# Performance work log

Hardware: AMD Instinct MI355X
Metric: run time of the kernel (lower is better)

## Reference

```python
import jax, jax.numpy as jnp
from jax import lax


D_MODEL = 2048
BATCH = 8
SEQ = 4096
DEPTH = 2

D_MIX = D_MODEL
ATT_GROUPS = ((128, 1), (512, 4), (2048, 16))
N_ATT_GROUPS = len(ATT_GROUPS)
ATT_WIDTH = D_MIX // 4
ATT_HEAD_DIM = 64
ATT_HEADS = ATT_WIDTH // ATT_HEAD_DIM
ATT_QKV = N_ATT_GROUPS * ATT_WIDTH
ROT_DIM = ATT_HEAD_DIM // 4
ROPE_THETA = 500000.0
ATT_BLOCK = 128
SGU_WIDTH = D_MIX // 4
SGU_GROUPS = 4
SGU_GROUP_DIM = SGU_WIDTH // SGU_GROUPS
SGU_CHUNK = 128
MLSTM_WIDTH = D_MIX - ATT_WIDTH - SGU_WIDTH
MLSTM_HEADS = 4
MLSTM_HEAD_DIM = MLSTM_WIDTH // MLSTM_HEADS
MLSTM_CHUNK = 128
CONV_WIDTH = 4
LN_EPS = 1e-5

SPLIT_SIZES = (
    ATT_QKV, ATT_QKV, ATT_QKV, ATT_WIDTH,
    SGU_WIDTH, SGU_WIDTH, SGU_WIDTH,
    MLSTM_WIDTH, MLSTM_WIDTH, MLSTM_WIDTH,
    MLSTM_WIDTH, MLSTM_WIDTH,
    MLSTM_HEADS, MLSTM_HEADS,
)
D_IN = sum(SPLIT_SIZES)


F32 = jnp.float32


def split_columns(z):
    idx, acc = [], 0
    for s in SPLIT_SIZES[:-1]:
        acc += s
        idx.append(acc)
    return jnp.split(z, idx, axis=-1)


def layer_norm(x, g, b):
    xf = x.astype(F32)
    mu = xf.mean(-1, keepdims=True)
    var = jnp.square(xf - mu).mean(-1, keepdims=True)
    return ((xf - mu) * lax.rsqrt(var + LN_EPS) * g + b).astype(x.dtype)


def head_norm(h, g):
    B, S, _ = h.shape
    hh = h.reshape(B, S, MLSTM_HEADS, MLSTM_HEAD_DIM)
    mu = hh.mean(-1, keepdims=True)
    var = jnp.square(hh - mu).mean(-1, keepdims=True)
    return ((hh - mu) * lax.rsqrt(var + LN_EPS)).reshape(B, S, MLSTM_WIDTH) * g


def rope_tables(positions):
    half = ROT_DIM // 2
    inv_freq = ROPE_THETA ** (-jnp.arange(half, dtype=F32) * 2.0 / ROT_DIM)
    ang = positions.astype(F32)[..., None] * inv_freq
    return jnp.cos(ang)[:, :, None, :], jnp.sin(ang)[:, :, None, :]


def apply_partial_rope(t, cos, sin):
    half = ROT_DIM // 2
    tr = t[..., :ROT_DIM].astype(F32)
    t1, t2 = tr[..., :half], tr[..., half:]
    rot = jnp.concatenate([t1 * cos - t2 * sin, t2 * cos + t1 * sin], axis=-1)
    return jnp.concatenate([rot.astype(t.dtype), t[..., ROT_DIM:]], axis=-1)


def dilated_window_attention(q, k, v, window, dilation):
    B, S, H, hd = q.shape
    reach = window // dilation
    L = S // dilation
    nb = -(-L // ATT_BLOCK)
    Lp = nb * ATT_BLOCK

    def to_sub(t):
        t = t.astype(F32).reshape(B, L, dilation, H, hd).transpose(0, 2, 3, 1, 4)
        t = jnp.pad(t, ((0, 0), (0, 0), (0, 0), (0, Lp - L), (0, 0)))
        return t.reshape(B, dilation, H, nb, ATT_BLOCK, hd)

    def with_prev(t):
        prev = jnp.pad(t, ((0, 0), (0, 0), (0, 0), (1, 0), (0, 0), (0, 0)))[:, :, :, :-1]
        return jnp.concatenate([prev, t], axis=4)

    qb, kb, vb = to_sub(q), to_sub(k), to_sub(v)
    kw, vw = with_prev(kb), with_prev(vb)
    s = jnp.einsum('bdhnqc,bdhnkc->bdhnqk', qb, kw) * (hd ** -0.5)
    qi = jnp.arange(ATT_BLOCK)[:, None] + ATT_BLOCK
    ki = jnp.arange(2 * ATT_BLOCK)[None, :]
    dist = qi - ki
    band = (dist >= 0) & (dist <= reach)
    blk_ids = jnp.arange(nb)[:, None, None]
    valid = band[None] & ((blk_ids > 0) | (ki >= ATT_BLOCK)[None])
    s = jnp.where(valid, s, -jnp.inf)
    m = s.max(-1, keepdims=True)
    p = jnp.exp(s - m)
    l = p.sum(-1, keepdims=True)
    o = jnp.einsum('bdhnqk,bdhnkc->bdhnqc', p, vw) / l
    lse = (m + jnp.log(l))[..., 0]
    o = o.reshape(B, dilation, H, Lp, hd)[:, :, :, :L].transpose(0, 3, 1, 2, 4).reshape(B, S, H, hd)
    lse = lse.reshape(B, dilation, H, Lp)[..., :L].transpose(0, 3, 1, 2).reshape(B, S, H)
    return o, lse


def spatial_gating(u, v, ln_g, ln_b, w_s, b_s):
    B, S, _ = v.shape
    v = layer_norm(v, ln_g, ln_b)
    nc = S // SGU_CHUNK
    vc = v.reshape(B, nc, SGU_CHUNK, SGU_GROUPS, SGU_GROUP_DIM)
    w = w_s * jnp.tril(jnp.ones((SGU_CHUNK, SGU_CHUNK), dtype=w_s.dtype))
    mixed = jnp.einsum('gts,bcsgk->bctgk', w, vc) + b_s.T[None, None, :, :, None]
    return u * mixed.reshape(B, S, SGU_WIDTH)


def causal_depthwise_conv(x, w, b):
    y = lax.conv_general_dilated(
        x, w[:, None, :], window_strides=(1,), padding=[(CONV_WIDTH - 1, 0)],
        dimension_numbers=('NWC', 'WIO', 'NWC'), feature_group_count=x.shape[-1])
    return y + b


def mlstm_chunkwise(q, k, v, ig, lf):
    B, H, S, d = q.shape
    L = MLSTM_CHUNK
    nc = S // L

    def chunks(t):
        return jnp.moveaxis(t.reshape(B, H, nc, L, *t.shape[3:]), 2, 0)

    xs = (chunks(q), chunks(k), chunks(v), chunks(ig), chunks(lf))
    causal = jnp.tril(jnp.ones((L, L), dtype=bool))

    def step(carry, inp):
        C, n, m = carry
        qc, kc, vc, ic, fc = inp
        b = jnp.cumsum(fc, axis=-1)
        g = b[..., -1]
        D = jnp.where(causal, b[..., :, None] - b[..., None, :] + ic[..., None, :], -jnp.inf)
        m_inter = b + m[..., None]
        m_t = jnp.maximum(D.max(-1), m_inter)
        inter = jnp.exp(m_inter - m_t)
        sc = jnp.einsum('bhtd,bhsd->bhts', qc, kc) * jnp.exp(D - m_t[..., None])
        num = jnp.einsum('bhts,bhsd->bhtd', sc, vc) + inter[..., None] * jnp.einsum('bhtk,bhkv->bhtv', qc, C)
        den = sc.sum(-1) + inter * jnp.einsum('bhtk,bhk->bht', qc, n)
        h = num / jnp.maximum(jnp.abs(den), jnp.exp(-m_t))[..., None]
        a = g[..., None] - b + ic
        m_new = jnp.maximum(g + m, a.max(-1))
        decay = jnp.exp(g + m - m_new)
        wts = jnp.exp(a - m_new[..., None])
        C = decay[..., None, None] * C + jnp.einsum('bhs,bhsk,bhsv->bhkv', wts, kc, vc)
        n = decay[..., None] * n + jnp.einsum('bhs,bhsk->bhk', wts, kc)
        return (C, n, m_new), h

    init = (jnp.zeros((B, H, d, d), F32), jnp.zeros((B, H, d), F32), jnp.full((B, H), -jnp.inf, F32))
    _, hs = lax.scan(step, init, xs)
    return jnp.moveaxis(hs, 0, 2).reshape(B, H, S, d)


def mixer_sublayer(x, cos, sin, w_in, sgu_ln_g, sgu_ln_b, w_spatial, b_spatial,
                   conv_w, conv_b, b_igate, b_fgate, head_norm_g, w_out):
    B, S, _ = x.shape
    (aq, ak, av, ag, su, sv, sg, mq, mk, mv, mo, mg, mi, mf) = split_columns(x @ w_in)

    nh = N_ATT_GROUPS * ATT_HEADS
    aq = apply_partial_rope(aq.reshape(B, S, nh, ATT_HEAD_DIM), cos, sin)
    ak = apply_partial_rope(ak.reshape(B, S, nh, ATT_HEAD_DIM), cos, sin)
    av = av.reshape(B, S, nh, ATT_HEAD_DIM)
    outs, lses = [], []
    for gi, (window, dilation) in enumerate(ATT_GROUPS):
        hs = slice(gi * ATT_HEADS, (gi + 1) * ATT_HEADS)
        o, lse = dilated_window_attention(aq[:, :, hs], ak[:, :, hs], av[:, :, hs], window, dilation)
        outs.append(o)
        lses.append(lse)
    wts = jax.nn.softmax(jnp.stack(lses), axis=0)
    att = jnp.einsum('gbsh,gbshc->bshc', wts, jnp.stack(outs)).reshape(B, S, ATT_WIDTH).astype(x.dtype)

    sgu = spatial_gating(jax.nn.gelu(su, approximate=False), jax.nn.gelu(sv, approximate=False),
                         sgu_ln_g, sgu_ln_b, w_spatial, b_spatial)

    qk = jax.nn.silu(causal_depthwise_conv(jnp.concatenate([mq, mk], axis=-1), conv_w, conv_b))
    mq, mk = jnp.split(qk, 2, axis=-1)

    def heads(t):
        return t.astype(F32).reshape(B, S, MLSTM_HEADS, MLSTM_HEAD_DIM).transpose(0, 2, 1, 3)

    ig = (mi.astype(F32) + b_igate).transpose(0, 2, 1)
    lf = jax.nn.log_sigmoid(mf.astype(F32) + b_fgate).transpose(0, 2, 1)
    h = mlstm_chunkwise(heads(mq), heads(mk) * (MLSTM_HEAD_DIM ** -0.5), heads(mv), ig, lf)
    h = h.transpose(0, 2, 1, 3).reshape(B, S, MLSTM_WIDTH) * jax.nn.sigmoid(mo.astype(F32))
    ml = head_norm(h, head_norm_g).astype(x.dtype)

    mix = jnp.concatenate([att * jax.nn.silu(ag), sgu * jax.nn.silu(sg), ml * jax.nn.silu(mg)], axis=-1)
    return (mix @ w_out).astype(x.dtype)


def setup_inputs(seed: int = 0) -> dict:
    key = jax.random.key(seed)
    ks = jax.random.split(key, 16)
    beta = (8.0 * DEPTH) ** -0.25
    x = jax.random.normal(ks[0], (BATCH, SEQ, D_MODEL), F32)
    positions = jnp.broadcast_to(jnp.arange(SEQ, dtype=jnp.int32)[None, :], (BATCH, SEQ))
    w_in = jax.random.normal(ks[1], (DEPTH, D_MODEL, D_IN), F32) * D_MODEL ** -0.5
    sgu_ln_g = 1.0 + 0.1 * jax.random.normal(ks[2], (DEPTH, SGU_WIDTH), F32)
    sgu_ln_b = 0.1 * jax.random.normal(ks[3], (DEPTH, SGU_WIDTH), F32)
    w_spatial = jax.random.normal(ks[4], (DEPTH, SGU_GROUPS, SGU_CHUNK, SGU_CHUNK), F32) * SGU_CHUNK ** -0.5
    b_spatial = 1.0 + 0.1 * jax.random.normal(ks[5], (DEPTH, SGU_GROUPS, SGU_CHUNK), F32)
    conv_w = jax.random.normal(ks[6], (DEPTH, CONV_WIDTH, 2 * MLSTM_WIDTH), F32) * CONV_WIDTH ** -0.5
    conv_b = 0.01 * jax.random.normal(ks[7], (DEPTH, 2 * MLSTM_WIDTH), F32)
    b_igate = 0.1 * jax.random.normal(ks[8], (DEPTH, MLSTM_HEADS), F32)
    b_fgate = jnp.linspace(3.0, 6.0, MLSTM_HEADS, dtype=F32)[None, :] + 0.1 * jax.random.normal(ks[9], (DEPTH, MLSTM_HEADS), F32)
    head_norm_g = 1.0 + 0.1 * jax.random.normal(ks[10], (DEPTH, MLSTM_WIDTH), F32)
    w_out = jax.random.normal(ks[11], (DEPTH, D_MIX, D_MODEL), F32) * (D_MIX ** -0.5) * beta
    ln_g = 1.0 + 0.1 * jax.random.normal(ks[12], (DEPTH, D_MODEL), F32)
    ln_b = 0.1 * jax.random.normal(ks[13], (DEPTH, D_MODEL), F32)
    return {'x': x, 'positions': positions, 'w_in': w_in, 'sgu_ln_g': sgu_ln_g, 'sgu_ln_b': sgu_ln_b,
            'w_spatial': w_spatial, 'b_spatial': b_spatial, 'conv_w': conv_w, 'conv_b': conv_b,
            'b_igate': b_igate, 'b_fgate': b_fgate, 'head_norm_g': head_norm_g, 'w_out': w_out,
            'ln_g': ln_g, 'ln_b': ln_b}


def reference(x, positions, w_in, sgu_ln_g, sgu_ln_b, w_spatial, b_spatial, conv_w, conv_b,
              b_igate, b_fgate, head_norm_g, w_out, ln_g, ln_b):
    alpha = (2.0 * DEPTH) ** 0.25
    cos, sin = rope_tables(positions)
    for l in range(DEPTH):
        y = mixer_sublayer(x, cos, sin, w_in[l], sgu_ln_g[l], sgu_ln_b[l], w_spatial[l], b_spatial[l],
                           conv_w[l], conv_b[l], b_igate[l], b_fgate[l], head_norm_g[l], w_out[l])
        x = layer_norm(alpha * x + y, ln_g[l], ln_b[l])
    return x
```

## Files before the change

### kernel.hip

```cpp
#include <hip/hip_runtime.h>
#include <hip/hip_cooperative_groups.h>
#include <cstdio>
#include <cstdint>
namespace cg = cooperative_groups;
namespace pg8 {
#define PG8_LAS __attribute__((address_space(3)))
typedef unsigned short bf16_t;
typedef short bf16x8 __attribute__((ext_vector_type(8)));
typedef float f32x4 __attribute__((ext_vector_type(4)));
typedef unsigned u32x4 __attribute__((ext_vector_type(4)));
constexpr int BM = 256, BK = 64, HALF = 128, HTB = HALF * BK * 2  , STAGE_BYTES = 8 * HTB, NXCD = 8, WGM = 8;

__host__ __device__ __forceinline__ int lds_byte(int r, int c) { const int st = (r >> 4) * 2 + (c >> 5), rr = r & 15, cc = c & 31, ob = rr * 64 + cc * 2; return st * 1024 + (ob ^ (((ob >> 9) & 1) << 5)); }
__host__ __device__ __forceinline__ void stage_rc(int b, int& R, int& C) { const int st = b / 1024, sb = b % 1024, swz = sb ^ (((sb >> 9) & 1) << 5); R = (st >> 1) * 16 + swz / 64; C = (st & 1) * 32 + (swz % 64) / 2; }
__host__ __device__ __forceinline__ int perm32(int rho) { const int n = rho >> 4, i = rho & 15; return 8 * (i >> 2) + 4 * n + (i & 3); }

struct Unit { int pm, pn; };
struct Gemm { const bf16_t* A; const bf16_t* Bt; int M, N, K; };

struct StaticOrder {
    int nM, nN, nwg, G, c;
    __host__ __device__ void init(int M, int N, int G_, int c_) { nM = M / BM; nN = N / BM; nwg = nM * nN; G = G_; c = c_; }
    __host__ __device__ bool next(int i, Unit& u) const {
        const long L = (long)i * G + c; if (L >= nwg) return false;
// ... 184 lines not shown
constexpr int NB = 8, SEQ = 4096, M = NB * SEQ, D = 2048, DIN = 11784, NZ = 11776, DEPTH = 2;
constexpr int Z_AQ = 0, Z_AK = 1536, Z_AV = 3072, Z_AG = 4608, Z_SU = 5120, Z_SV = 5632, Z_SG = 6144, Z_MQ = 6656, Z_MK = 7680, Z_MV = 8704, Z_MO = 9728, Z_MG = 10752;
constexpr size_t MiB = 1u << 20;
constexpr size_t WIN_BYTES = (size_t)NZ * D * 2, WOUT_BYTES = (size_t)D * D * 2;
constexpr size_t WS_WIN = 1 * MiB, WS_WOUT = WS_WIN + 2 * WIN_BYTES, WS_GATES = WS_WOUT + 2 * WOUT_BYTES, WS_LSE = WS_GATES + (size_t)M * 8 * 4;
constexpr size_t WS_XB = 114 * MiB, WS_Z = WS_XB + (size_t)M * D * 2, WS_END = WS_Z + (size_t)M * NZ * 2;
static_assert(WS_LSE + (size_t)M * 24 * 4 <= WS_XB, "ws map");
constexpr int LDS_BYTES = 159744;
constexpr float LN_EPS = 1e-5f;

typedef unsigned short bf16;
typedef short bf16x8 __attribute__((ext_vector_type(8)));
typedef float f32x4 __attribute__((ext_vector_type(4)));
typedef unsigned u32x4 __attribute__((ext_vector_type(4)));
typedef unsigned u32x2 __attribute__((ext_vector_type(2)));
typedef short s16x4 __attribute__((ext_vector_type(4)));
#define LAS __attribute__((address_space(3)))

struct Args {
    const float* x; const int* pos; const float* w_in; const float* sgu_ln_g; const float* sgu_ln_b; const float* w_spatial; const float* b_spatial;
    const float* conv_w; const float* conv_b; const float* b_igate; const float* b_fgate; const float* head_norm_g; const float* w_out; const float* ln_g; const float* ln_b;
    float* out; unsigned char* ws;
};

__device__ __forceinline__ float bflo(unsigned w) { return __builtin_bit_cast(float, w << 16); }
__device__ __forceinline__ float bfhi(unsigned w) { return __builtin_bit_cast(float, w & 0xffff0000u); }
__device__ __forceinline__ float bf1(bf16 u) { return __builtin_bit_cast(float, (unsigned)u << 16); }
typedef float f32x2_t __attribute__((ext_vector_type(2)));
typedef __bf16 bf16x2_t __attribute__((ext_vector_type(2)));
__device__ __forceinline__ unsigned pk2(float lo, float hi) { const f32x2_t v = {lo, hi}; return __builtin_bit_cast(unsigned, __builtin_convertvector(v, bf16x2_t)); }
__device__ __forceinline__ unsigned f2bf(float f) { return pk2(f, 0.f) & 0xffffu; }
#define UNPACK8(v, f) do { f[0] = bflo(v.x); f[1] = bfhi(v.x); f[2] = bflo(v.y); f[3] = bfhi(v.y); f[4] = bflo(v.z); f[5] = bfhi(v.z); f[6] = bflo(v.w); f[7] = bfhi(v.w); } while (0)
#define PACK8(f) ((u32x4){pk2(f[0], f[1]), pk2(f[2], f[3]), pk2(f[4], f[5]), pk2(f[6], f[7])})
__device__ __forceinline__ float silu_f(float y) { return y / (1.f + __expf(-y)); }
__device__ __forceinline__ float sigmoid_f(float y) { return 1.f / (1.f + __expf(-y)); }
__device__ __forceinline__ float gelu_f(float v) {
    const float av = fabsf(v), t = __builtin_amdgcn_rcpf(av * 0.2316418882f + 1.0f);
    float q = t * 0.5307027145f + (-0.7265760135f); q = q * t + 0.7107068705f; q = q * t + (-0.142248368f); q = q * t + 0.127414796f; q = q * t;
    const float e = __builtin_amdgcn_exp2f((v * v) * (-0.72134752044f));
    const float m = v * (q * e);
    return v < 0.f ? m : v - m;
}
__device__ __forceinline__ f32x4 mfma16(bf16x8 a, bf16x8 b, f32x4 c) { return __builtin_amdgcn_mfma_f32_16x16x32_bf16(a, b, c, 0, 0, 0); }
__device__ __forceinline__ bf16x8 frag_kc(const LAS bf16* base, int ld, int r0, int k0, int lane) {
    return *(const LAS bf16x8*)(base + (r0 + (lane & 15)) * ld + k0 + 8 * (lane >> 4));
}
__device__ __forceinline__ s16x4 tr_rd(const LAS bf16* p) { return __builtin_bit_cast(s16x4, __builtin_amdgcn_ds_read_tr16_b64_v4i16((LAS s16x4*)p)); }
__device__ __forceinline__ bf16x8 frag_ks(const LAS bf16* base, int ld, int k0, int r0, int lane) {
    const int g = lane >> 4, q = (lane & 15) >> 2, p = lane & 3;
    const LAS bf16* a = base + (k0 + 8 * g + q) * ld + r0 + 4 * p;
    const s16x4 lo = tr_rd(a), hi = tr_rd(a + 4 * ld);
    return (bf16x8){lo[0], lo[1], lo[2], lo[3], hi[0], hi[1], hi[2], hi[3]};
}
__device__ __forceinline__ float wave_sum(float v) {
#pragma unroll
    for (int o = 1; o < 64; o <<= 1) v += __shfl_xor(v, o);
    return v;
}
__device__ __forceinline__ float sum16(float v) { v += __shfl_xor(v, 1); v += __shfl_xor(v, 2); v += __shfl_xor(v, 4); v += __shfl_xor(v, 8); return v; }
__device__ __forceinline__ float max16(float v) { v = fmaxf(v, __shfl_xor(v, 1)); v = fmaxf(v, __shfl_xor(v, 2)); v = fmaxf(v, __shfl_xor(v, 4)); v = fmaxf(v, __shfl_xor(v, 8)); return v; }
#define LDS_WAIT() asm volatile("s_waitcnt lgkmcnt(0)" ::: "memory")
#define OPQ(x) asm volatile("" : "+s"(x))
typedef const Args __attribute__((address_space(4)))* KArgs;
__device__ __forceinline__ Args load_args(KArgs p) {
#if defined(__HIP_DEVICE_COMPILE__)
    asm volatile("" : "+s"(p)); return *p;
#else
    return Args{};
// ... 81 lines not shown
        UNPACK8(rows[3 + t], cur);
#pragma unroll
        for (int e = 0; e < 8; ++e) { const float sv = bb[e] + w0[e] * x3[e] + w1[e] * x2[e] + w2[e] * x1[e] + w3[e] * cur[e]; y[e] = silu_f(sv) * sc; x3[e] = x2[e]; x2[e] = x1[e]; x1[e] = cur[e]; }
        *(u32x4*)(Q + (size_t)(r0 + t) * 2048 + c0) = PACK8(y);
    }
}

constexpr int SGU_VLD = 520;
__device__ __forceinline__ void sgu_unit(KArgs kp, int l, int u, LAS unsigned char* lds, bool dry = false) {
    const Args A = load_args(kp);
    unsigned char* ws = A.ws; OPQ(ws); OPQ(l);
    const int tid = opq_tid(), lane = tid & 63, w = tid >> 6;
    bf16* Z = (bf16*)(ws + WS_Z);
    LAS bf16* VN = (LAS bf16*)lds;
    const size_t t0 = (size_t)u * 128;
    {
        u32x4 raw[16];
#pragma unroll
        for (int tt = 0; tt < 16; ++tt) raw[tt] = *(const u32x4*)(Z + (t0 + 16 * w + tt) * NZ + Z_SV + 8 * lane);
#pragma unroll
        for (int tt = 0; tt < 16; ++tt) *(LAS u32x4*)(VN + (16 * w + tt) * SGU_VLD + 8 * lane) = raw[tt];
        float g8[8], b8[8];
#pragma unroll
        for (int e = 0; e < 8; ++e) { g8[e] = A.sgu_ln_g[l * 512 + 8 * lane + e]; b8[e] = A.sgu_ln_b[l * 512 + 8 * lane + e]; }
#pragma unroll 1
        for (int tt = 0; tt < 16; ++tt) { const int t = 16 * w + tt;
            const u32x4 rv = *(const LAS u32x4*)(VN + t * SGU_VLD + 8 * lane); float f[8]; UNPACK8(rv, f);
            float sm = 0.f;
#pragma unroll
            for (int e = 0; e < 8; ++e) { f[e] = gelu_f(f[e]); sm += f[e]; }
            const float mean = wave_sum(sm) * (1.f / 512.f); float q = 0.f;
#pragma unroll
            for (int e = 0; e < 8; ++e) { f[e] -= mean; q += f[e] * f[e]; }
            const float rstd = rsqrtf(wave_sum(q) * (1.f / 512.f) + LN_EPS);
#pragma unroll
            for (int e = 0; e < 8; ++e) f[e] = f[e] * rstd * g8[e] + b8[e];
            *(LAS u32x4*)(VN + t * SGU_VLD + 8 * lane) = PACK8(f);
        }
    }
    __syncthreads();
    const int fr = lane & 15, fq = lane >> 4, trow = 16 * w + fr;
    bf16* zr = Z + (t0 + trow) * NZ;
#pragma unroll 1
    for (int g = 0; g < 4; ++g) {
        f32x4 acc[8];
#pragma unroll
        for (int mt = 0; mt < 8; ++mt) acc[mt] = (f32x4){0.f, 0.f, 0.f, 0.f};
        u32x2 su2[8], sg2[8];
#pragma unroll
        for (int mt = 0; mt < 8; ++mt) { su2[mt] = *(const u32x2*)(zr + Z_SU + g * 128 + 16 * mt + 4 * fq); sg2[mt] = *(const u32x2*)(zr + Z_SG + g * 128 + 16 * mt + 4 * fq); }
        const float* wrow = A.w_spatial + (((size_t)l * 4 + g) * 128 + trow) * 128;
        const float bs = A.b_spatial[((size_t)l * 4 + g) * 128 + trow];
        for (int ks = 0; ks <= (w >> 1); ++ks) {
            const int s0 = 32 * ks + 8 * fq;
            const f32x4 wa = *(const f32x4*)(wrow + s0), wb = *(const f32x4*)(wrow + s0 + 4);
            float wf[8] = {wa[0], wa[1], wa[2], wa[3], wb[0], wb[1], wb[2], wb[3]};
#pragma unroll
            for (int e = 0; e < 8; ++e) wf[e] = (s0 + e <= trow) ? wf[e] : 0.f;
            const u32x4 bp = PACK8(wf); const bf16x8 bfrag = __builtin_bit_cast(bf16x8, bp);
#pragma unroll
            for (int mt = 0; mt < 8; ++mt) acc[mt] = mfma16(frag_ks(VN, SGU_VLD, 32 * ks, g * 128 + 16 * mt, lane), bfrag, acc[mt]);
        }
#pragma unroll
        for (int mt = 0; mt < 8; ++mt) {
            const float u0 = gelu_f(bflo(su2[mt].x)), u1 = gelu_f(bfhi(su2[mt].x)), u2 = gelu_f(bflo(su2[mt].y)), u3 = gelu_f(bfhi(su2[mt].y));
            const float g0 = silu_f(bflo(sg2[mt].x)), g1 = silu_f(bfhi(sg2[mt].x)), g2 = silu_f(bflo(sg2[mt].y)), g3 = silu_f(bfhi(sg2[mt].y));
            const u32x2 o = {pk2(u0 * (acc[mt][0] + bs) * g0, u1 * (acc[mt][1] + bs) * g1), pk2(u2 * (acc[mt][2] + bs) * g2, u3 * (acc[mt][3] + bs) * g3)};
// ... 51 lines not shown
    for (int k = 0; k < 5; ++k) { const int idx = tid + 512 * k;
        if (idx < 2304) { const int row = idx / 6, ch = 2 + idx % 6, isK = row >= 128, ri = isK ? row - 128 : row;
            *(LAS u32x4*)((isK ? Ks : Qs) + ri * AT_LD + 8 * ch) = pr[2 + k]; } }
#pragma unroll
    for (int k = 0; k < 4; ++k) { const int idx = tid + 512 * k, row = idx >> 3, ch = idx & 7; *(LAS u32x4*)(Vs + row * AT_LD + 8 * ch) = pr[7 + k]; }
}
__device__ __forceinline__ bf16x8 frag_ks_pair(const LAS bf16* base, int ld, int k0, int r0, int lane) {
    const int g = lane >> 4, q = (lane & 15) >> 2, p = lane & 3;
    const LAS bf16* a = base + (k0 + 4 * g + q) * ld + r0 + 4 * p;
    const s16x4 lo = tr_rd(a), hi = tr_rd(a + 16 * ld);
    return (bf16x8){lo[0], lo[1], lo[2], lo[3], hi[0], hi[1], hi[2], hi[3]};
}
__device__ __forceinline__ void attn_compute(bf16* Z, float* LSE, const AttnId& a, LAS unsigned char* lds, int tid, bool dry, unsigned char* ws) {
    const int lane = tid & 63, w = tid >> 6, fr = lane & 15, fq = lane >> 4, n = a.n;
    LAS bf16* Qs = (LAS bf16*)(lds + AT_Q); LAS bf16* Ks = (LAS bf16*)(lds + AT_K); LAS bf16* Vs = (LAS bf16*)(lds + AT_V);
    const bf16x8 q0 = frag_kc(Qs, AT_LD, 16 * w, 0, lane), q1 = frag_kc(Qs, AT_LD, 16 * w, 32, lane);
    f32x4 s[10];
    float mx = -INFINITY;
#pragma unroll
    for (int tt = 0; tt < 9; ++tt) { const int kt = w + tt;
        f32x4 acc = {0.f, 0.f, 0.f, 0.f};
        acc = mfma16(frag_kc(Ks, AT_LD, 16 * kt, 0, lane), q0, acc); acc = mfma16(frag_kc(Ks, AT_LD, 16 * kt, 32, lane), q1, acc);
        const bool tile_ok = (n > 0) || (kt >= 8);
#pragma unroll
        for (int j = 0; j < 4; ++j) { const int dl = fr - 4 * fq - j; const bool ok = tile_ok && (tt == 0 ? dl <= 0 : (tt == 8 ? dl >= 0 : true));
            acc[j] = ok ? acc[j] * 0.125f : -INFINITY; mx = fmaxf(mx, acc[j]); }
        s[tt] = acc;
    }
    mx = fmaxf(mx, __shfl_xor(mx, 16)); mx = fmaxf(mx, __shfl_xor(mx, 32));
    float ls = 0.f;
#pragma unroll
    for (int tt = 0; tt < 9; ++tt)
#pragma unroll
        for (int j = 0; j < 4; ++j) { const float p = __expf(s[tt][j] - mx); ls += p; s[tt][j] = p; }
    s[9] = (f32x4){0.f, 0.f, 0.f, 0.f};
    ls += __shfl_xor(ls, 16); ls += __shfl_xor(ls, 32);
    f32x4 o[4];
#pragma unroll
    for (int nt = 0; nt < 4; ++nt) o[nt] = (f32x4){0.f, 0.f, 0.f, 0.f};
#pragma unroll
    for (int k2 = 0; k2 < 5; ++k2) {
        const u32x4 pp = {pk2(s[2 * k2][0], s[2 * k2][1]), pk2(s[2 * k2][2], s[2 * k2][3]), pk2(s[2 * k2 + 1][0], s[2 * k2 + 1][1]), pk2(s[2 * k2 + 1][2], s[2 * k2 + 1][3])};
        const bf16x8 pf = __builtin_bit_cast(bf16x8, pp);
#pragma unroll
        for (int nt = 0; nt < 4; ++nt) o[nt] = mfma16(frag_ks_pair(Vs, AT_LD, 16 * (w + 2 * k2), 16 * nt, lane), pf, o[nt]); }
    const int isub = 128 * n + 16 * w + fr; const size_t tok = (size_t)a.b * SEQ + (size_t)isub * a.d + a.r; const float inv = 1.f / ls;
    bf16* orow = dry ? (bf16*)ws + tid * 64 : Z + tok * NZ + Z_AQ + a.hc;
#pragma unroll
    for (int nt = 0; nt < 4; ++nt) *(u32x2*)(orow + 16 * nt + 4 * fq) = (u32x2){pk2(o[nt][0] * inv, o[nt][1] * inv), pk2(o[nt][2] * inv, o[nt][3] * inv)};
    if (fq == 0) (dry ? (float*)ws + 65536 + tid : LSE + tok * 24 + a.g * 8 + a.h)[0] = mx + __logf(ls);
}
__device__ __forceinline__ void attn_phase(KArgs kp, LAS unsigned char* lds, int G, bool dry = false) {
    const Args A = load_args(kp);
    unsigned char* ws = A.ws; OPQ(ws);
    const int tid = opq_tid();
    bf16* Z = (bf16*)(ws + WS_Z); float* LSE = (float*)(ws + WS_LSE);
    constexpr int N_ATT = 6144;
    if (tid < 128) { const int row = 256 + (tid >> 3), ch = tid & 7; unsigned z = 0u; asm volatile("" : "+v"(z)); *(LAS u32x4*)((LAS bf16*)(lds + AT_V) + row * AT_LD + 8 * ch) = (u32x4){z, z, z, z}; }
    u32x4 pr[11]; int ppos;
    int it = blockIdx.x;
    AttnId cur = attn_decode(it < N_ATT ? it : 0);
    if (it < N_ATT) attn_issue(Z, A.pos, cur, tid, pr, ppos);
    for (; it < N_ATT; it += G) {
        attn_commit(lds, tid, pr, ppos);
        __syncthreads();
        const int nx = it + G;
        const AttnId nxt = attn_decode(nx < N_ATT ? nx : 0);
        if (nx < N_ATT) attn_issue(Z, A.pos, nxt, tid, pr, ppos);
        attn_compute(Z, LSE, cur, lds, tid, dry, ws);
        __syncthreads();
        cur = nxt;
    }
}

constexpr int ML_KLD = 264, ML_VLD = 48, ML_CLD = 264;
constexpr int ML_K = 0, ML_V = ML_K + 128 * ML_KLD * 2, ML_VW = ML_V + 128 * ML_VLD * 2, ML_C = ML_VW + 128 * ML_VLD * 2, ML_S = ML_C + 48 * ML_CLD * 2, ML_SBUF = 6 * 128 * 4, ML_G = ML_S + 2 * ML_SBUF, ML_END = ML_G + 4096 * 8;
static_assert(ML_END <= LDS_BYTES - 64, "mlstm LDS");
__device__ __forceinline__ float mlstm_scalars(LAS float* sb, float ig0, float ig1, float f0, float f1, float mcar, int lane) {
    const float lf0 = fminf(f0, 0.f) - log1pf(__expf(-fabsf(f0))), lf1 = fminf(f1, 0.f) - log1pf(__expf(-fabsf(f1)));
    const float pr = lf0 + lf1; float inc = pr;
#pragma unroll
    for (int o = 1; o < 64; o <<= 1) { const float t = __shfl_up(inc, o); if (lane >= o) inc += t; }
    const float b0 = inc - pr + lf0, b1 = inc;
    const float u0 = ig0 - b0, u1 = ig1 - b1;
    float pmx = fmaxf(u0, u1);
#pragma unroll
    for (int o = 1; o < 64; o <<= 1) { const float t = __shfl_up(pmx, o); if (lane >= o) pmx = fmaxf(pmx, t); }
    float ex = __shfl_up(pmx, 1); if (lane == 0) ex = -INFINITY;
    const float pm0 = fmaxf(ex, u0), pm1 = pmx;
    const float mt0 = b0 + fmaxf(mcar, pm0), mt1 = b1 + fmaxf(mcar, pm1);
    const float gtot = __shfl(b1, 63), pmall = __shfl(pm1, 63);
    const float mnew = fmaxf(gtot + mcar, gtot + pmall);
    sb[2 * lane] = b0; sb[2 * lane + 1] = b1; sb[128 + 2 * lane] = u0; sb[128 + 2 * lane + 1] = u1; sb[256 + 2 * lane] = mt0; sb[256 + 2 * lane + 1] = mt1;
    sb[384 + 2 * lane] = __expf(b0 + mcar - mt0); sb[384 + 2 * lane + 1] = __expf(b1 + mcar - mt1);
    sb[512 + 2 * lane] = __expf(gtot + u0 - mnew); sb[512 + 2 * lane + 1] = __expf(gtot + u1 - mnew);
    if (lane == 0) sb[640] = __expf(gtot + mcar - mnew);
    return mnew;
}
__device__ __forceinline__ void mlstm_unit(KArgs kp, int l, int u, LAS unsigned char* lds, bool dry = false) {
    const Args A = load_args(kp);
    unsigned char* ws = A.ws; OPQ(ws); OPQ(l);
    const int tid = opq_tid(), lane = tid & 63, w = tid >> 6, fr = lane & 15, fq = lane >> 4;
    const int b = u >> 5, h = (u >> 3) & 3, js = u & 7;
    bf16* Z = (bf16*)(ws + WS_Z); const bf16* QKC = (const bf16*)(ws + WS_XB); const float* GT = (const float*)(ws + WS_GATES);
    LAS bf16* Ks = (LAS bf16*)(lds + ML_K); LAS bf16* Vs = (LAS bf16*)(lds + ML_V); LAS bf16* Vw = (LAS bf16*)(lds + ML_VW); LAS bf16* CsT = (LAS bf16*)(lds + ML_C);
    const float bi = A.b_igate[l * 4 + h], bfg = A.b_fgate[l * 4 + h];
    f32x4 st[2][3];
#pragma unroll
    for (int a = 0; a < 2; ++a)
#pragma unroll
        for (int c = 0; c < 3; ++c) st[a][c] = (f32x4){0.f, 0.f, 0.f, 0.f};
    float mcar = -INFINITY;
    const size_t tb = (size_t)b * SEQ;
    const int vs = tid >> 2, vch = tid & 3;
    u32x4 kreg[8]; u32x4 vraw; bf16x8 qf[8], qn[8];
    LAS f32x2_t* gl = (LAS f32x2_t*)(lds + ML_G);
    {   float ga[8], gb[8];
#pragma unroll
        for (int k = 0; k < 8; ++k) { const float* gp = GT + (tb + tid + 512 * k) * 8; ga[k] = gp[h]; gb[k] = gp[4 + h]; }
#pragma unroll
        for (int k = 0; k < 8; ++k) gl[tid + 512 * k] = (f32x2_t){ga[k] + bi, gb[k] + bfg};
    }
#pragma unroll
    for (int k = 0; k < 8; ++k) { const int idx = tid + 512 * k, sr = idx >> 5, ch = idx & 31; kreg[k] = *(const u32x4*)(QKC + (tb + sr) * 2048 + 1024 + h * 256 + 8 * ch); }
    vraw = *(const u32x4*)(Z + (tb + vs) * NZ + Z_MV + h * 256 + 32 * js + 8 * vch);
    { const bf16* qp = QKC + (tb + 16 * w + fr) * 2048 + h * 256 + 8 * fq;
#pragma unroll
      for (int ks = 0; ks < 8; ++ks) qf[ks] = __builtin_bit_cast(bf16x8, *(const u32x4*)(qp + 32 * ks)); }
#pragma unroll
    for (int ks = 0; ks < 8; ++ks) qn[ks] = qf[ks];
    __syncthreads();
    if (w == 0) { const f32x2_t g0 = gl[2 * lane], g1 = gl[2 * lane + 1]; mcar = mlstm_scalars((LAS float*)(lds + ML_S), g0.x, g1.x, g0.y, g1.y, mcar, lane); }
    __syncthreads();
#pragma unroll 1
    for (int c = 0; c < 32; ++c) {
        const size_t t0 = tb + (size_t)c * 128, t1 = t0 + 128;
        const bool more = c < 31;
        LAS float* sb = (LAS float*)(lds + ML_S + (c & 1) * ML_SBUF); LAS float* sbn = (LAS float*)(lds + ML_S + ((c + 1) & 1) * ML_SBUF);
#pragma unroll
        for (int k = 0; k < 8; ++k) { const int idx = tid + 512 * k, sr = idx >> 5, ch = idx & 31; *(LAS u32x4*)(Ks + sr * ML_KLD + 8 * ch) = kreg[k]; }
        *(LAS u32x4*)(Vs + vs * ML_VLD + 8 * vch) = vraw;
        {   const float wt = sb[512 + vs]; float f[8]; UNPACK8(vraw, f);
#pragma unroll
            for (int e = 0; e < 8; ++e) f[e] *= wt;
            *(LAS u32x4*)(Vw + vs * ML_VLD + 8 * vch) = PACK8(f); }
        if (tid < 256) { const int sr = tid >> 1, ch = 4 + (tid & 1);
            *(LAS u32x4*)(Vs + sr * ML_VLD + 8 * ch) = (u32x4){(ch == 4) ? 0x3f80u : 0u, 0u, 0u, 0u};
            *(LAS u32x4*)(Vw + sr * ML_VLD + 8 * ch) = (u32x4){(ch == 4) ? f2bf(sb[512 + sr]) : 0u, 0u, 0u, 0u}; }
        __syncthreads();
        if (more) {
#pragma unroll
            for (int k = 0; k < 8; ++k) { const int idx = tid + 512 * k, sr = idx >> 5, ch = idx & 31; kreg[k] = *(const u32x4*)(QKC + (t1 + sr) * 2048 + 1024 + h * 256 + 8 * ch); }
            vraw = *(const u32x4*)(Z + (t1 + vs) * NZ + Z_MV + h * 256 + 32 * js + 8 * vch);
            const bf16* qp = QKC + (t1 + 16 * w + fr) * 2048 + h * 256 + 8 * fq;
#pragma unroll
            for (int ks = 0; ks < 8; ++ks) qn[ks] = __builtin_bit_cast(bf16x8, *(const u32x4*)(qp + 32 * ks));
        }
        const int tq = 16 * w + fr;
        const float btq = sb[tq], mtq = sb[256 + tq], itr = sb[384 + tq];
        f32x4 num[3], qc[3];
#pragma unroll
        for (int nt = 0; nt < 3; ++nt) { num[nt] = (f32x4){0.f, 0.f, 0.f, 0.f}; qc[nt] = (f32x4){0.f, 0.f, 0.f, 0.f}; }
#pragma unroll 1
        for (int k2 = 0; k2 <= (w >> 1); ++k2) {
            u32x4 pp;
            {   f32x4 a0 = {0.f, 0.f, 0.f, 0.f};
#pragma unroll
                for (int ks = 0; ks < 8; ++ks) a0 = mfma16(frag_kc(Ks, ML_KLD, 32 * k2, 32 * ks, lane), qf[ks], a0);
                const f32x4 us = *(const LAS f32x4*)(sb + 128 + 32 * k2 + 4 * fq);
                const bool diag = (2 * k2 == w);
                float p[4];
#pragma unroll
                for (int j = 0; j < 4; ++j) p[j] = (!diag || 4 * fq + j <= fr) ? a0[j] * __expf(btq + us[j] - mtq) : 0.f;
                pp.x = pk2(p[0], p[1]); pp.y = pk2(p[2], p[3]); }
            if (2 * k2 + 1 <= w) {
                f32x4 a1 = {0.f, 0.f, 0.f, 0.f};
#pragma unroll
                for (int ks = 0; ks < 8; ++ks) a1 = mfma16(frag_kc(Ks, ML_KLD, 32 * k2 + 16, 32 * ks, lane), qf[ks], a1);
                const f32x4 us = *(const LAS f32x4*)(sb + 128 + 32 * k2 + 16 + 4 * fq);
                const bool diag = (2 * k2 + 1 == w);
                float p[4];
#pragma unroll
                for (int j = 0; j < 4; ++j) p[j] = (!diag || 4 * fq + j <= fr) ? a1[j] * __expf(btq + us[j] - mtq) : 0.f;
                pp.z = pk2(p[0], p[1]); pp.w = pk2(p[2], p[3]);
            } else { pp.z = 0u; pp.w = 0u; }
            const bf16x8 pf = __builtin_bit_cast(bf16x8, pp);
#pragma unroll
            for (int nt = 0; nt < 3; ++nt) num[nt] = mfma16(frag_ks_pair(Vs, ML_VLD, 32 * k2, 16 * nt, lane), pf, num[nt]);
        }
        if (more && w == 0) { const f32x2_t g0 = gl[(c + 1) * 128 + 2 * lane], g1 = gl[(c + 1) * 128 + 2 * lane + 1]; mcar = mlstm_scalars(sbn, g0.x, g1.x, g0.y, g1.y, mcar, lane); }
        if (c > 0) {
#pragma unroll
            for (int ks = 0; ks < 8; ++ks)
#pragma unroll
                for (int nt = 0; nt < 3; ++nt) qc[nt] = mfma16(frag_kc(CsT, ML_CLD, 16 * nt, 32 * ks, lane), qf[ks], qc[nt]);
        }
#pragma unroll
        for (int ks = 0; ks < 8; ++ks) qf[ks] = qn[ks];
        {
            const float dd = num[2][0] + itr * qc[2][0]; const float den = __shfl(dd, fr);
            const float inv = 1.f / fmaxf(fabsf(den), __expf(-mtq));
            bf16* hp = dry ? (bf16*)ws + tid * 64 : Z + (t0 + tq) * NZ + Z_MV + h * 256 + 32 * js;
#pragma unroll
            for (int nt = 0; nt < 2; ++nt) *(u32x2*)(hp + 16 * nt + 4 * fq) = (u32x2){pk2((num[nt][0] + itr * qc[nt][0]) * inv, (num[nt][1] + itr * qc[nt][1]) * inv), pk2((num[nt][2] + itr * qc[nt][2]) * inv, (num[nt][3] + itr * qc[nt][3]) * inv)};
        }
        {
            const float dec = sb[640];
#pragma unroll
            for (int a = 0; a < 2; ++a)
#pragma unroll
                for (int nt = 0; nt < 3; ++nt) st[a][nt] = st[a][nt] * dec;
#pragma unroll
            for (int ks = 0; ks < 4; ++ks) {
                bf16x8 bfr[3];
#pragma unroll
                for (int nt = 0; nt < 3; ++nt) bfr[nt] = frag_ks(Vw, ML_VLD, 32 * ks, 16 * nt, lane);
#pragma unroll
                for (int a = 0; a < 2; ++a) { const bf16x8 af = frag_ks(Ks, ML_KLD, 32 * ks, 32 * w + 16 * a, lane);
#pragma unroll
                    for (int nt = 0; nt < 3; ++nt) st[a][nt] = mfma16(af, bfr[nt], st[a][nt]); }
            }
        }
        __syncthreads();
#pragma unroll
        for (int a = 0; a < 2; ++a)
#pragma unroll
            for (int nt = 0; nt < 3; ++nt)
                *(LAS u32x2*)(CsT + (16 * nt + fr) * ML_CLD + 32 * w + 16 * a + 4 * fq) = (u32x2){pk2(st[a][nt][0], st[a][nt][1]), pk2(st[a][nt][2], st[a][nt][3])};
    }
    __syncthreads();
}

__device__ __forceinline__ void finish_phase(KArgs kp, int l, int G) {
    const Args A = load_args(kp);
    unsigned char* ws = A.ws; OPQ(ws); OPQ(l);
    const int tid = opq_tid(), lane = tid & 63, wave = tid >> 6, gw = blockIdx.x * 8 + wave, NGW = G * 8;
    const bf16* Z = (const bf16*)(ws + WS_Z); const float* LSE = (const float*)(ws + WS_LSE); bf16* MIX = (bf16*)(ws + WS_XB);
    float hg[16];
#pragma unroll
    for (int e = 0; e < 16; ++e) hg[e] = A.head_norm_g[l * 1024 + 16 * lane + e];
    for (int m = gw; m < M; m += NGW) {
        const bf16* zr = Z + (size_t)m * NZ; bf16* mr = MIX + (size_t)m * 2048;
        {
            const int hh = lane >> 3; const float* lp = LSE + (size_t)m * 24 + hh;
            const float l0 = lp[0], l1 = lp[8], l2 = lp[16], mx = fmaxf(l0, fmaxf(l1, l2));
            float e0 = __expf(l0 - mx), e1 = __expf(l1 - mx), e2 = __expf(l2 - mx); const float inv = 1.f / (e0 + e1 + e2); e0 *= inv; e1 *= inv; e2 *= inv;
            const u32x4 r0 = *(const u32x4*)(zr + Z_AQ + 8 * lane), r1 = *(const u32x4*)(zr + Z_AQ + 512 + 8 * lane), r2 = *(const u32x4*)(zr + Z_AQ + 1024 + 8 * lane), rg = *(const u32x4*)(zr + Z_AG + 8 * lane);
            float o0[8], o1[8], o2[8], gg[8], y[8]; UNPACK8(r0, o0); UNPACK8(r1, o1); UNPACK8(r2, o2); UNPACK8(rg, gg);
#pragma unroll
            for (int e = 0; e < 8; ++e) y[e] = (e0 * o0[e] + e1 * o1[e] + e2 * o2[e]) * silu_f(gg[e]);
            *(u32x4*)(mr + 8 * lane) = PACK8(y);
        }
        *(u32x4*)(mr + 512 + 8 * lane) = *(const u32x4*)(zr + Z_SU + 8 * lane);
        {
            float x[16], gm[16];
#pragma unroll
            for (int c2 = 0; c2 < 2; ++c2) { const u32x4 hv = *(const u32x4*)(zr + Z_MV + 16 * lane + 8 * c2), ov = *(const u32x4*)(zr + Z_MO + 16 * lane + 8 * c2), gv = *(const u32x4*)(zr + Z_MG + 16 * lane + 8 * c2);
                float hf[8], of[8], gf[8]; UNPACK8(hv, hf); UNPACK8(ov, of); UNPACK8(gv, gf);
#pragma unroll
                for (int e = 0; e < 8; ++e) { x[8 * c2 + e] = hf[e] * sigmoid_f(of[e]); gm[8 * c2 + e] = gf[e]; } }
            float s = 0.f;
#pragma unroll
            for (int e = 0; e < 16; ++e) s += x[e];
            const float mean = sum16(s) * (1.f / 256.f); float q = 0.f;
#pragma unroll
            for (int e = 0; e < 16; ++e) { x[e] -= mean; q += x[e] * x[e]; }
            const float rstd = rsqrtf(sum16(q) * (1.f / 256.f) + LN_EPS);
            float y0[8], y1[8];
#pragma unroll
            for (int e = 0; e < 8; ++e) { y0[e] = x[e] * rstd * hg[e] * silu_f(gm[e]); y1[e] = x[8 + e] * rstd * hg[8 + e] * silu_f(gm[8 + e]); }
            *(u32x4*)(mr + 1024 + 16 * lane) = PACK8(y0); *(u32x4*)(mr + 1024 + 16 * lane + 8) = PACK8(y1);
        }
    }
}

__device__ __forceinline__ void ln_phase(KArgs kp, int l, int G, LAS unsigned char* lds) {
    const Args A = load_args(kp);
    unsigned char* ws = A.ws; OPQ(ws); OPQ(l);
    const int tid = opq_tid(), lane = tid & 63, wave = tid >> 6, gw = blockIdx.x * 8 + wave, NGW = G * 8;
    const bool more = (l + 1 < DEPTH);
    LAS f32x4* wg = (LAS f32x4*)lds;
    if (more) { load_gate_w(A.w_in + (size_t)(l + 1) * D * DIN, wg); }
    __syncthreads();
    bf16* XB = (bf16*)(ws + WS_XB); float* GT = (float*)(ws + WS_GATES);
    f32x4 gv[8], bv[8];
#pragma unroll
    for (int i = 0; i < 8; ++i) { gv[i] = *((const f32x4*)(A.ln_g + (size_t)l * D) + lane + 64 * i); bv[i] = *((const f32x4*)(A.ln_b + (size_t)l * D) + lane + 64 * i); }
    for (int m = gw; m < M; m += NGW) {
        f32x4* xr = (f32x4*)(A.out + (size_t)m * D) + lane;
        f32x4 v[8]; float s = 0.f;
#pragma unroll
        for (int i = 0; i < 8; ++i) { v[i] = xr[64 * i]; s += (v[i][0] + v[i][1]) + (v[i][2] + v[i][3]); }
        const float mean = wave_sum(s) * (1.f / D); float q = 0.f;
#pragma unroll
        for (int i = 0; i < 8; ++i) { v[i] = v[i] - mean; q += (v[i][0] * v[i][0] + v[i][1] * v[i][1]) + (v[i][2] * v[i][2] + v[i][3] * v[i][3]); }
        const float rstd = rsqrtf(wave_sum(q) * (1.f / D) + LN_EPS);
#pragma unroll
        for (int i = 0; i < 8; ++i) { v[i] = v[i] * rstd * gv[i] + bv[i]; xr[64 * i] = v[i]; }
        if (more) {
            u32x2* o = (u32x2*)(XB + (size_t)m * D) + lane;
#pragma unroll
            for (int i = 0; i < 8; ++i) o[64 * i] = (u32x2){pk2(v[i][0], v[i][1]), pk2(v[i][2], v[i][3])};
            gate_dots(v, wg, GT + (size_t)m * 8, lane);
        }
    }
    __syncthreads();
}

constexpr size_t WS_BAR = 512 * 1024;
constexpr int LDS_MISC = LDS_BYTES - 64;
#define XB_TMO      128
#define XB_XCNT(j)  (256  + 64 * (j))
#define XB_XSUB(j)  (1280 + 64 * (j))
#define XB_XGEN(j)  (2304 + 64 * (j))
#define XB_TOP      3328
#define XB_TOPGEN   3392
#define XCD_BAR_WORDS 3456
#define XB_SPIN_CAP (1u << 18)

__device__ __forceinline__ unsigned xb_ld(unsigned* p)              { return __hip_atomic_load(p, __ATOMIC_RELAXED, __HIP_MEMORY_SCOPE_AGENT); }
__device__ __forceinline__ unsigned xb_add(unsigned* p, unsigned v) { return __hip_atomic_fetch_add(p, v, __ATOMIC_RELAXED, __HIP_MEMORY_SCOPE_AGENT); }
__device__ __forceinline__ unsigned xb_xcc_id() { return (unsigned)__builtin_amdgcn_s_getreg((3 << 11) | 20) & 0xFu; }
#define XB_SPIN(cond, bar) do { unsigned _sp = 0; while (cond) { __builtin_amdgcn_s_sleep(1); \
    if ((++_sp & 255u) == 0u) { if (xb_ld(&(bar)[XB_TMO])) break; if (_sp > XB_SPIN_CAP) { atomicAdd(&(bar)[XB_TMO], 1u); break; } } } } while (0)

struct XcdBarrier {
    unsigned* bar; unsigned x;
    volatile LAS unsigned* st;
};
// ... 182 lines not shown
```

Baseline: 5.200 ms.

## Use raw hardware transcendentals, drop q prefetch registers, remap mLSTM unit order

Result: faster. 4.964 ms (-4.5%).

```diff
diff --git a/kernel.hip b/kernel.hip
--- a/kernel.hip
+++ b/kernel.hip
@@ -240,8 +240,12 @@
 __device__ __forceinline__ unsigned f2bf(float f) { return pk2(f, 0.f) & 0xffffu; }
 #define UNPACK8(v, f) do { f[0] = bflo(v.x); f[1] = bfhi(v.x); f[2] = bflo(v.y); f[3] = bfhi(v.y); f[4] = bflo(v.z); f[5] = bfhi(v.z); f[6] = bflo(v.w); f[7] = bfhi(v.w); } while (0)
 #define PACK8(f) ((u32x4){pk2(f[0], f[1]), pk2(f[2], f[3]), pk2(f[4], f[5]), pk2(f[6], f[7])})
-__device__ __forceinline__ float silu_f(float y) { return y / (1.f + __expf(-y)); }
-__device__ __forceinline__ float sigmoid_f(float y) { return 1.f / (1.f + __expf(-y)); }
+__device__ __forceinline__ float fexp(float x) { return __builtin_amdgcn_exp2f(x * 1.4426950408889634f); }
+__device__ __forceinline__ float flog(float x) { return __builtin_amdgcn_logf(x) * 0.6931471805599453f; }
+__device__ __forceinline__ float frcp(float x) { return __builtin_amdgcn_rcpf(x); }
+__device__ __forceinline__ float frsq(float x) { return __builtin_amdgcn_rsqf(x); }
+__device__ __forceinline__ float silu_f(float y) { return y * frcp(1.f + fexp(-y)); }
+__device__ __forceinline__ float sigmoid_f(float y) { return frcp(1.f + fexp(-y)); }
 __device__ __forceinline__ float gelu_f(float v) {
     const float av = fabsf(v), t = __builtin_amdgcn_rcpf(av * 0.2316418882f + 1.0f);
     float q = t * 0.5307027145f + (-0.7265760135f); q = q * t + 0.7107068705f; q = q * t + (-0.142248368f); q = q * t + 0.127414796f; q = q * t;
@@ -389,7 +393,7 @@
             const float mean = wave_sum(sm) * (1.f / 512.f); float q = 0.f;
 #pragma unroll
             for (int e = 0; e < 8; ++e) { f[e] -= mean; q += f[e] * f[e]; }
-            const float rstd = rsqrtf(wave_sum(q) * (1.f / 512.f) + LN_EPS);
+            const float rstd = frsq(wave_sum(q) * (1.f / 512.f) + LN_EPS);
 #pragma unroll
             for (int e = 0; e < 8; ++e) f[e] = f[e] * rstd * g8[e] + b8[e];
             *(LAS u32x4*)(VN + t * SGU_VLD + 8 * lane) = PACK8(f);
@@ -507,7 +511,7 @@
 #pragma unroll
     for (int tt = 0; tt < 9; ++tt)
 #pragma unroll
-        for (int j = 0; j < 4; ++j) { const float p = __expf(s[tt][j] - mx); ls += p; s[tt][j] = p; }
+        for (int j = 0; j < 4; ++j) { const float p = fexp(s[tt][j] - mx); ls += p; s[tt][j] = p; }
     s[9] = (f32x4){0.f, 0.f, 0.f, 0.f};
     ls += __shfl_xor(ls, 16); ls += __shfl_xor(ls, 32);
     f32x4 o[4];
@@ -519,11 +523,11 @@
         const bf16x8 pf = __builtin_bit_cast(bf16x8, pp);
 #pragma unroll
         for (int nt = 0; nt < 4; ++nt) o[nt] = mfma16(frag_ks_pair(Vs, AT_LD, 16 * (w + 2 * k2), 16 * nt, lane), pf, o[nt]); }
-    const int isub = 128 * n + 16 * w + fr; const size_t tok = (size_t)a.b * SEQ + (size_t)isub * a.d + a.r; const float inv = 1.f / ls;
+    const int isub = 128 * n + 16 * w + fr; const size_t tok = (size_t)a.b * SEQ + (size_t)isub * a.d + a.r; const float inv = frcp(ls);
     bf16* orow = dry ? (bf16*)ws + tid * 64 : Z + tok * NZ + Z_AQ + a.hc;
 #pragma unroll
     for (int nt = 0; nt < 4; ++nt) *(u32x2*)(orow + 16 * nt + 4 * fq) = (u32x2){pk2(o[nt][0] * inv, o[nt][1] * inv), pk2(o[nt][2] * inv, o[nt][3] * inv)};
-    if (fq == 0) (dry ? (float*)ws + 65536 + tid : LSE + tok * 24 + a.g * 8 + a.h)[0] = mx + __logf(ls);
+    if (fq == 0) (dry ? (float*)ws + 65536 + tid : LSE + tok * 24 + a.g * 8 + a.h)[0] = mx + flog(ls);
 }
 __device__ __forceinline__ void attn_phase(KArgs kp, LAS unsigned char* lds, int G, bool dry = false) {
     const Args A = load_args(kp);
@@ -552,7 +556,7 @@
 constexpr int ML_K = 0, ML_V = ML_K + 128 * ML_KLD * 2, ML_VW = ML_V + 128 * ML_VLD * 2, ML_C = ML_VW + 128 * ML_VLD * 2, ML_S = ML_C + 48 * ML_CLD * 2, ML_SBUF = 6 * 128 * 4, ML_G = ML_S + 2 * ML_SBUF, ML_END = ML_G + 4096 * 8;
 static_assert(ML_END <= LDS_BYTES - 64, "mlstm LDS");
 __device__ __forceinline__ float mlstm_scalars(LAS float* sb, float ig0, float ig1, float f0, float f1, float mcar, int lane) {
-    const float lf0 = fminf(f0, 0.f) - log1pf(__expf(-fabsf(f0))), lf1 = fminf(f1, 0.f) - log1pf(__expf(-fabsf(f1)));
+    const float lf0 = fminf(f0, 0.f) - log1pf(fexp(-fabsf(f0))), lf1 = fminf(f1, 0.f) - log1pf(fexp(-fabsf(f1)));
     const float pr = lf0 + lf1; float inc = pr;
 #pragma unroll
     for (int o = 1; o < 64; o <<= 1) { const float t = __shfl_up(inc, o); if (lane >= o) inc += t; }
@@ -567,16 +571,16 @@
     const float gtot = __shfl(b1, 63), pmall = __shfl(pm1, 63);
     const float mnew = fmaxf(gtot + mcar, gtot + pmall);
     sb[2 * lane] = b0; sb[2 * lane + 1] = b1; sb[128 + 2 * lane] = u0; sb[128 + 2 * lane + 1] = u1; sb[256 + 2 * lane] = mt0; sb[256 + 2 * lane + 1] = mt1;
-    sb[384 + 2 * lane] = __expf(b0 + mcar - mt0); sb[384 + 2 * lane + 1] = __expf(b1 + mcar - mt1);
-    sb[512 + 2 * lane] = __expf(gtot + u0 - mnew); sb[512 + 2 * lane + 1] = __expf(gtot + u1 - mnew);
-    if (lane == 0) sb[640] = __expf(gtot + mcar - mnew);
+    sb[384 + 2 * lane] = fexp(b0 + mcar - mt0); sb[384 + 2 * lane + 1] = fexp(b1 + mcar - mt1);
+    sb[512 + 2 * lane] = fexp(gtot + u0 - mnew); sb[512 + 2 * lane + 1] = fexp(gtot + u1 - mnew);
+    if (lane == 0) sb[640] = fexp(gtot + mcar - mnew);
     return mnew;
 }
 __device__ __forceinline__ void mlstm_unit(KArgs kp, int l, int u, LAS unsigned char* lds, bool dry = false) {
     const Args A = load_args(kp);
     unsigned char* ws = A.ws; OPQ(ws); OPQ(l);
     const int tid = opq_tid(), lane = tid & 63, w = tid >> 6, fr = lane & 15, fq = lane >> 4;
-    const int b = u >> 5, h = (u >> 3) & 3, js = u & 7;
+    const int pr_ = (u & 7) * 4 + (u >> 6), js = (u >> 3) & 7, b = pr_ >> 2, h = pr_ & 3;
     bf16* Z = (bf16*)(ws + WS_Z); const bf16* QKC = (const bf16*)(ws + WS_XB); const float* GT = (const float*)(ws + WS_GATES);
     LAS bf16* Ks = (LAS bf16*)(lds + ML_K); LAS bf16* Vs = (LAS bf16*)(lds + ML_V); LAS bf16* Vw = (LAS bf16*)(lds + ML_VW); LAS bf16* CsT = (LAS bf16*)(lds + ML_C);
     const float bi = A.b_igate[l * 4 + h], bfg = A.b_fgate[l * 4 + h];
@@ -588,7 +592,7 @@
     float mcar = -INFINITY;
     const size_t tb = (size_t)b * SEQ;
     const int vs = tid >> 2, vch = tid & 3;
-    u32x4 kreg[8]; u32x4 vraw; bf16x8 qf[8], qn[8];
+    u32x4 kreg[8]; u32x4 vraw; bf16x8 qf[8];
     LAS f32x2_t* gl = (LAS f32x2_t*)(lds + ML_G);
     {   float ga[8], gb[8];
 #pragma unroll
@@ -602,8 +606,6 @@
     { const bf16* qp = QKC + (tb + 16 * w + fr) * 2048 + h * 256 + 8 * fq;
 #pragma unroll
       for (int ks = 0; ks < 8; ++ks) qf[ks] = __builtin_bit_cast(bf16x8, *(const u32x4*)(qp + 32 * ks)); }
-#pragma unroll
-    for (int ks = 0; ks < 8; ++ks) qn[ks] = qf[ks];
     __syncthreads();
     if (w == 0) { const f32x2_t g0 = gl[2 * lane], g1 = gl[2 * lane + 1]; mcar = mlstm_scalars((LAS float*)(lds + ML_S), g0.x, g1.x, g0.y, g1.y, mcar, lane); }
     __syncthreads();
@@ -627,9 +629,6 @@
 #pragma unroll
             for (int k = 0; k < 8; ++k) { const int idx = tid + 512 * k, sr = idx >> 5, ch = idx & 31; kreg[k] = *(const u32x4*)(QKC + (t1 + sr) * 2048 + 1024 + h * 256 + 8 * ch); }
             vraw = *(const u32x4*)(Z + (t1 + vs) * NZ + Z_MV + h * 256 + 32 * js + 8 * vch);
-            const bf16* qp = QKC + (t1 + 16 * w + fr) * 2048 + h * 256 + 8 * fq;
-#pragma unroll
-            for (int ks = 0; ks < 8; ++ks) qn[ks] = __builtin_bit_cast(bf16x8, *(const u32x4*)(qp + 32 * ks));
         }
         const int tq = 16 * w + fr;
         const float btq = sb[tq], mtq = sb[256 + tq], itr = sb[384 + tq];
@@ -646,7 +645,7 @@
                 const bool diag = (2 * k2 == w);
                 float p[4];
 #pragma unroll
-                for (int j = 0; j < 4; ++j) p[j] = (!diag || 4 * fq + j <= fr) ? a0[j] * __expf(btq + us[j] - mtq) : 0.f;
+                for (int j = 0; j < 4; ++j) p[j] = (!diag || 4 * fq + j <= fr) ? a0[j] * fexp(btq + us[j] - mtq) : 0.f;
                 pp.x = pk2(p[0], p[1]); pp.y = pk2(p[2], p[3]); }
             if (2 * k2 + 1 <= w) {
                 f32x4 a1 = {0.f, 0.f, 0.f, 0.f};
@@ -656,7 +655,7 @@
                 const bool diag = (2 * k2 + 1 == w);
                 float p[4];
 #pragma unroll
-                for (int j = 0; j < 4; ++j) p[j] = (!diag || 4 * fq + j <= fr) ? a1[j] * __expf(btq + us[j] - mtq) : 0.f;
+                for (int j = 0; j < 4; ++j) p[j] = (!diag || 4 * fq + j <= fr) ? a1[j] * fexp(btq + us[j] - mtq) : 0.f;
                 pp.z = pk2(p[0], p[1]); pp.w = pk2(p[2], p[3]);
             } else { pp.z = 0u; pp.w = 0u; }
             const bf16x8 pf = __builtin_bit_cast(bf16x8, pp);
@@ -670,11 +669,12 @@
 #pragma unroll
                 for (int nt = 0; nt < 3; ++nt) qc[nt] = mfma16(frag_kc(CsT, ML_CLD, 16 * nt, 32 * ks, lane), qf[ks], qc[nt]);
         }
-#pragma unroll
-        for (int ks = 0; ks < 8; ++ks) qf[ks] = qn[ks];
+        if (more) { const bf16* qp = QKC + (t1 + 16 * w + fr) * 2048 + h * 256 + 8 * fq;
+#pragma unroll
+            for (int ks = 0; ks < 8; ++ks) qf[ks] = __builtin_bit_cast(bf16x8, *(const u32x4*)(qp + 32 * ks)); }
         {
             const float dd = num[2][0] + itr * qc[2][0]; const float den = __shfl(dd, fr);
-            const float inv = 1.f / fmaxf(fabsf(den), __expf(-mtq));
+            const float inv = frcp(fmaxf(fabsf(den), fexp(-mtq)));
             bf16* hp = dry ? (bf16*)ws + tid * 64 : Z + (t0 + tq) * NZ + Z_MV + h * 256 + 32 * js;
 #pragma unroll
             for (int nt = 0; nt < 2; ++nt) *(u32x2*)(hp + 16 * nt + 4 * fq) = (u32x2){pk2((num[nt][0] + itr * qc[nt][0]) * inv, (num[nt][1] + itr * qc[nt][1]) * inv), pk2((num[nt][2] + itr * qc[nt][2]) * inv, (num[nt][3] + itr * qc[nt][3]) * inv)};
@@ -719,7 +719,7 @@
         {
             const int hh = lane >> 3; const float* lp = LSE + (size_t)m * 24 + hh;
             const float l0 = lp[0], l1 = lp[8], l2 = lp[16], mx = fmaxf(l0, fmaxf(l1, l2));
-            float e0 = __expf(l0 - mx), e1 = __expf(l1 - mx), e2 = __expf(l2 - mx); const float inv = 1.f / (e0 + e1 + e2); e0 *= inv; e1 *= inv; e2 *= inv;
+            float e0 = fexp(l0 - mx), e1 = fexp(l1 - mx), e2 = fexp(l2 - mx); const float inv = frcp(e0 + e1 + e2); e0 *= inv; e1 *= inv; e2 *= inv;
             const u32x4 r0 = *(const u32x4*)(zr + Z_AQ + 8 * lane), r1 = *(const u32x4*)(zr + Z_AQ + 512 + 8 * lane), r2 = *(const u32x4*)(zr + Z_AQ + 1024 + 8 * lane), rg = *(const u32x4*)(zr + Z_AG + 8 * lane);
             float o0[8], o1[8], o2[8], gg[8], y[8]; UNPACK8(r0, o0); UNPACK8(r1, o1); UNPACK8(r2, o2); UNPACK8(rg, gg);
 #pragma unroll
@@ -740,7 +740,7 @@
             const float mean = sum16(s) * (1.f / 256.f); float q = 0.f;
 #pragma unroll
             for (int e = 0; e < 16; ++e) { x[e] -= mean; q += x[e] * x[e]; }
-            const float rstd = rsqrtf(sum16(q) * (1.f / 256.f) + LN_EPS);
+            const float rstd = frsq(sum16(q) * (1.f / 256.f) + LN_EPS);
             float y0[8], y1[8];
 #pragma unroll
             for (int e = 0; e < 8; ++e) { y0[e] = x[e] * rstd * hg[e] * silu_f(gm[e]); y1[e] = x[8 + e] * rstd * hg[8 + e] * silu_f(gm[8 + e]); }
@@ -769,7 +769,7 @@
         const float mean = wave_sum(s) * (1.f / D); float q = 0.f;
 #pragma unroll
         for (int i = 0; i < 8; ++i) { v[i] = v[i] - mean; q += (v[i][0] * v[i][0] + v[i][1] * v[i][1]) + (v[i][2] * v[i][2] + v[i][3] * v[i][3]); }
-        const float rstd = rsqrtf(wave_sum(q) * (1.f / D) + LN_EPS);
+        const float rstd = frsq(wave_sum(q) * (1.f / D) + LN_EPS);
 #pragma unroll
         for (int i = 0; i < 8; ++i) { v[i] = v[i] * rstd * gv[i] + bv[i]; xr[64 * i] = v[i]; }
         if (more) {
```
